# Kernel optimization log

Measured on AMD Instinct MI355X. Metric: run time of the kernel, lower is better.

The kernel has to match this reference:

```python
import math
import jax, jax.numpy as jnp
from jax import lax

D_MODEL = 1024
BATCH = 16
SEQ = 2048
DEPTH = 2

N_EVEN = (DEPTH + 1) // 2
N_ODD = DEPTH // 2
EPS = 1e-6
RET_HEADS = 4
RET_HEAD_DIM = D_MODEL // 8
RET_WIDTH = RET_HEADS * RET_HEAD_DIM
RET_CHUNK = 128
ROPE_BASE = 10000.0
LRU_WIDTH = D_MODEL // 2
LRU_BLOCKS = 4
LRU_BLOCK_DIM = LRU_WIDTH // LRU_BLOCKS
CONV_WIDTH = 4
LRU_C = 8.0
IN_EVEN_WIDTH = 4 * RET_WIDTH + 2 * LRU_WIDTH
S5_GROUP = 16
S5_GROUPS = D_MODEL // S5_GROUP
S5_STATE = 64
S5_CHUNK = 128
DT_MIN = 0.001
DT_MAX = 0.1
D_FF = 2816


def rmsnorm(x, g):
    xf = x.astype(jnp.float32)
    y = xf * lax.rsqrt(jnp.mean(xf * xf, axis=-1, keepdims=True) + EPS)
    return (y * g.astype(jnp.float32)).astype(x.dtype)


def swiglu(x, w1, w3, w2):
    return (jax.nn.silu(x @ w1) * (x @ w3)) @ w2


def rope(x):
    S, Dh = x.shape[1], x.shape[-1]
    half = Dh // 2
    inv = ROPE_BASE ** (-jnp.arange(half, dtype=jnp.float32) / half)
    ang = jnp.arange(S, dtype=jnp.float32)[:, None] * inv[None, :]
    cos = jnp.cos(ang)[None, :, None, :]
    sin = jnp.sin(ang)[None, :, None, :]
    x1, x2 = x[..., :half], x[..., half:]
    return jnp.concatenate([x1 * cos - x2 * sin, x1 * sin + x2 * cos], axis=-1)


def retention_chunkwise(q, k, v):
    B_, S, H, Dh = q.shape
    C = RET_CHUNK
    N = S // C
    q = rope(q)
    k = rope(k) * (Dh ** -0.5)
    log_gamma = jnp.log1p(-jnp.power(2.0, -5.0 - jnp.arange(H, dtype=jnp.float32)))
    pos = jnp.arange(C, dtype=jnp.float32)
    diff = pos[:, None] - pos[None, :]
    decay = jnp.where(diff >= 0, jnp.exp(log_gamma[:, None, None] * jnp.maximum(diff, 0.0)), 0.0)
    qc = q.reshape(B_, N, C, H, Dh)
    kc = k.reshape(B_, N, C, H, Dh)
    vc = v.reshape(B_, N, C, H, Dh)
    scores = jnp.einsum('bnihd,bnjhd->bhnij', qc, kc) * decay[None, :, None, :, :]
    intra = jnp.einsum('bhnij,bnjhd->bnihd', scores, vc)
    k_decay = jnp.exp(log_gamma[:, None] * (C - 1.0 - pos)[None, :])
    kv = jnp.einsum('bnjhd,hj,bnjhe->nbhde', kc, k_decay, vc)
    chunk_decay = jnp.exp(log_gamma * C)[None, :, None, None]

    def step(R, kv_n):
        return R * chunk_decay + kv_n, R

    _, R_prev = lax.scan(step, jnp.zeros((B_, H, Dh, Dh), jnp.float32), kv)
    q_decay = jnp.exp(log_gamma[:, None] * (pos + 1.0)[None, :])
    cross = jnp.einsum('bnihd,hi,nbhde->bnihe', qc, q_decay, R_prev)
    return (intra + cross).reshape(B_, S, H, Dh)


def head_layernorm(x, g):
    mu = jnp.mean(x, axis=-1, keepdims=True)
    var = jnp.mean(jnp.square(x - mu), axis=-1, keepdims=True)
    y = (x - mu) * lax.rsqrt(var + EPS)
    B_, S, H, Dh = x.shape
    return y.reshape(B_, S, H * Dh) * g.astype(jnp.float32)


def causal_depthwise_conv(x, w, b):
    K = w.shape[0]
    S = x.shape[1]
    xp = jnp.pad(x, ((0, 0), (K - 1, 0), (0, 0)))
    out = b
    for tap in range(K):
        out = out + xp[:, tap:tap + S, :] * w[tap]
    return out


def rg_lru(x, w_a, b_a, w_i, b_i, lam):
    B_, S, W = x.shape
    xb = x.reshape(B_, S, LRU_BLOCKS, LRU_BLOCK_DIM)
    r = jax.nn.sigmoid(jnp.einsum('bsgi,gio->bsgo', xb, w_a.astype(jnp.float32)).reshape(B_, S, W) + b_a.astype(jnp.float32))
    i = jax.nn.sigmoid(jnp.einsum('bsgi,gio->bsgo', xb, w_i.astype(jnp.float32)).reshape(B_, S, W) + b_i.astype(jnp.float32))
    log_a = -LRU_C * r * jax.nn.softplus(-lam.astype(jnp.float32))
    a = jnp.exp(log_a)
    mult = jnp.sqrt(-jnp.expm1(2.0 * log_a))
    bx = mult * i * x

    def comb(c1, c2):
        a1, b1 = c1
        a2, b2 = c2
        return a1 * a2, a2 * b1 + b2

    _, h = lax.associative_scan(comb, (a, bx), axis=1)
    return h


def s5_ssm(u, lam_re, lam_im, log_dt, b_re, b_im, c_re, c_im, d):
    B_, S, H = u.shape
    G, P = lam_re.shape
    L = S5_CHUNK
    N = S // L
    lam_re = lam_re.astype(jnp.float32)
    lam_im = lam_im.astype(jnp.float32)
    dt = jnp.exp(log_dt.astype(jnp.float32))[:, None]
    mag = jnp.exp(lam_re * dt)
    lbar_re = mag * jnp.cos(lam_im * dt)
    lbar_im = mag * jnp.sin(lam_im * dt)
    den = lam_re * lam_re + lam_im * lam_im
    nr = lbar_re - 1.0
    ni = lbar_im
    f_re = ((nr * lam_re + ni * lam_im) / den)[..., None]
    f_im = ((ni * lam_re - nr * lam_im) / den)[..., None]
    b_re = b_re.astype(jnp.float32)
    b_im = b_im.astype(jnp.float32)
    bbar_re = f_re * b_re - f_im * b_im
    bbar_im = f_re * b_im + f_im * b_re
    c_re = c_re.astype(jnp.float32)
    c_im = c_im.astype(jnp.float32)
    a_re = jnp.broadcast_to(lbar_re, (B_, L, G, P))
    a_im = jnp.broadcast_to(lbar_im, (B_, L, G, P))
    uc = jnp.swapaxes(u.reshape(B_, N, L, G, S5_GROUP), 0, 1)

    def comb(c1, c2):
        ar1, ai1, br1, bi1 = c1
        ar2, ai2, br2, bi2 = c2
        return (ar1 * ar2 - ai1 * ai2,
                ar1 * ai2 + ai1 * ar2,
                ar2 * br1 - ai2 * bi1 + br2,
                ar2 * bi1 + ai2 * br1 + bi2)

    def chunk_step(h0, u_n):
        h0_re, h0_im = h0
        bu_re = jnp.einsum('blgc,gpc->blgp', u_n, bbar_re)
        bu_im = jnp.einsum('blgc,gpc->blgp', u_n, bbar_im)
        p_re, p_im, hl_re, hl_im = lax.associative_scan(comb, (a_re, a_im, bu_re, bu_im), axis=1)
        h_re = hl_re + p_re * h0_re[:, None] - p_im * h0_im[:, None]
        h_im = hl_im + p_re * h0_im[:, None] + p_im * h0_re[:, None]
        y = jnp.einsum('blgp,gcp->blgc', h_re, c_re) - jnp.einsum('blgp,gcp->blgc', h_im, c_im)
        return (h_re[:, -1], h_im[:, -1]), y

    h_init = (jnp.zeros((B_, G, P), jnp.float32), jnp.zeros((B_, G, P), jnp.float32))
    _, y = lax.scan(chunk_step, h_init, uc)
    y = jnp.swapaxes(y, 0, 1).reshape(B_, S, H)
    return y + d.astype(jnp.float32) * u


def even_mixer(h, w_in, w_out, ret_norm_g, conv_w, conv_b, w_a, b_a, w_i, b_i, lam):
    B_, S, _ = h.shape
    proj = (h @ w_in).astype(jnp.float32)
    q, k, v, g_ret, x_lru, g_lru = jnp.split(
        proj, [RET_WIDTH, 2 * RET_WIDTH, 3 * RET_WIDTH, 4 * RET_WIDTH, 4 * RET_WIDTH + LRU_WIDTH], axis=-1)
    shp = (B_, S, RET_HEADS, RET_HEAD_DIM)
    ret = retention_chunkwise(q.reshape(shp), k.reshape(shp), v.reshape(shp))
    ret = head_layernorm(ret, ret_norm_g) * jax.nn.silu(g_ret)
    xc = causal_depthwise_conv(x_lru, conv_w.astype(jnp.float32), conv_b.astype(jnp.float32))
    lru = rg_lru(xc, w_a, b_a, w_i, b_i, lam) * jax.nn.gelu(g_lru)
    merged = jnp.concatenate([ret, lru], axis=-1).astype(h.dtype)
    return merged @ w_out


def odd_mixer(h, lam_re, lam_im, log_dt, b_re, b_im, c_re, c_im, d, glu_w_a, glu_w_b):
    y = s5_ssm(h.astype(jnp.float32), lam_re, lam_im, log_dt, b_re, b_im, c_re, c_im, d)
    y = jax.nn.gelu(y).astype(h.dtype)
    return (y @ glu_w_a) * jax.nn.sigmoid(y @ glu_w_b)


def setup_inputs(seed: int = 0) -> dict:
    key = jax.random.key(seed)
    ks = jax.random.split(key, 32)
    f32 = jnp.float32

    def nrm(k, shape, scale):
        return jax.random.normal(k, shape, f32) * scale

    x = nrm(ks[0], (BATCH, SEQ, D_MODEL), 1.0)
    ffn_norm_g = 1.0 + nrm(ks[1], (DEPTH, 2, D_MODEL), 0.02)
    ffn_w1 = nrm(ks[2], (DEPTH, 2, D_MODEL, D_FF), D_MODEL ** -0.5)
    ffn_w3 = nrm(ks[3], (DEPTH, 2, D_MODEL, D_FF), D_MODEL ** -0.5)
    ffn_w2 = nrm(ks[4], (DEPTH, 2, D_FF, D_MODEL), D_FF ** -0.5)
    mix_norm_g = 1.0 + nrm(ks[5], (DEPTH, D_MODEL), 0.02)
    w_in_even = nrm(ks[6], (N_EVEN, D_MODEL, IN_EVEN_WIDTH), D_MODEL ** -0.5)
    w_out_even = nrm(ks[7], (N_EVEN, RET_WIDTH + LRU_WIDTH, D_MODEL), (RET_WIDTH + LRU_WIDTH) ** -0.5)
    ret_norm_g = 1.0 + nrm(ks[8], (N_EVEN, RET_WIDTH), 0.02)
    conv_w = nrm(ks[9], (N_EVEN, CONV_WIDTH, LRU_WIDTH), CONV_WIDTH ** -0.5)
    conv_b = nrm(ks[10], (N_EVEN, LRU_WIDTH), 0.01)
    lru_w_a = nrm(ks[11], (N_EVEN, LRU_BLOCKS, LRU_BLOCK_DIM, LRU_BLOCK_DIM), LRU_BLOCK_DIM ** -0.5)
    lru_b_a = nrm(ks[12], (N_EVEN, LRU_WIDTH), 0.01)
    lru_w_i = nrm(ks[13], (N_EVEN, LRU_BLOCKS, LRU_BLOCK_DIM, LRU_BLOCK_DIM), LRU_BLOCK_DIM ** -0.5)
    lru_b_i = nrm(ks[14], (N_EVEN, LRU_WIDTH), 0.01)
    a_c = jax.random.uniform(ks[15], (N_EVEN, LRU_WIDTH), f32, 0.9, 0.999)
    s = a_c ** (1.0 / LRU_C)
    lru_lambda = jnp.log(s) - jnp.log1p(-s)
    n = jnp.arange(S5_STATE, dtype=f32)
    s5_lambda_re = -0.5 + nrm(ks[16], (N_ODD, S5_GROUPS, S5_STATE), 0.01)
    s5_lambda_im = math.pi * n + nrm(ks[17], (N_ODD, S5_GROUPS, S5_STATE), 0.01)
    s5_log_dt = jax.random.uniform(ks[18], (N_ODD, S5_GROUPS), f32, math.log(DT_MIN), math.log(DT_MAX))
    s5_b_re = nrm(ks[19], (N_ODD, S5_GROUPS, S5_STATE, S5_GROUP), (2 * S5_GROUP) ** -0.5)
    s5_b_im = nrm(ks[20], (N_ODD, S5_GROUPS, S5_STATE, S5_GROUP), (2 * S5_GROUP) ** -0.5)
    s5_c_re = nrm(ks[21], (N_ODD, S5_GROUPS, S5_GROUP, S5_STATE), (2 * S5_STATE) ** -0.5)
    s5_c_im = nrm(ks[22], (N_ODD, S5_GROUPS, S5_GROUP, S5_STATE), (2 * S5_STATE) ** -0.5)
    s5_d = nrm(ks[23], (N_ODD, D_MODEL), 1.0)
    glu_w_a = nrm(ks[24], (N_ODD, D_MODEL, D_MODEL), D_MODEL ** -0.5)
    glu_w_b = nrm(ks[25], (N_ODD, D_MODEL, D_MODEL), D_MODEL ** -0.5)
    final_norm_g = 1.0 + nrm(ks[26], (D_MODEL,), 0.02)
    return {"x": x, "ffn_norm_g": ffn_norm_g, "ffn_w1": ffn_w1, "ffn_w3": ffn_w3, "ffn_w2": ffn_w2,
            "mix_norm_g": mix_norm_g, "w_in_even": w_in_even, "w_out_even": w_out_even,
            "ret_norm_g": ret_norm_g, "conv_w": conv_w, "conv_b": conv_b,
            "lru_w_a": lru_w_a, "lru_b_a": lru_b_a, "lru_w_i": lru_w_i, "lru_b_i": lru_b_i,
            "lru_lambda": lru_lambda, "s5_lambda_re": s5_lambda_re, "s5_lambda_im": s5_lambda_im,
            "s5_log_dt": s5_log_dt, "s5_b_re": s5_b_re, "s5_b_im": s5_b_im,
            "s5_c_re": s5_c_re, "s5_c_im": s5_c_im, "s5_d": s5_d,
            "glu_w_a": glu_w_a, "glu_w_b": glu_w_b, "final_norm_g": final_norm_g}


def reference(x, ffn_norm_g, ffn_w1, ffn_w3, ffn_w2, mix_norm_g, w_in_even, w_out_even,
              ret_norm_g, conv_w, conv_b, lru_w_a, lru_b_a, lru_w_i, lru_b_i, lru_lambda,
              s5_lambda_re, s5_lambda_im, s5_log_dt, s5_b_re, s5_b_im, s5_c_re, s5_c_im, s5_d,
# ... rest of the reference not shown
```

## Files before the change

### kernel.hip

```cpp
#include <hip/hip_runtime.h>
#include <hip/hip_cooperative_groups.h>
#include <cstdio>
#include <cstdint>
#include <cmath>
namespace cg = cooperative_groups;
namespace pg8 {
#define PG8_LAS __attribute__((address_space(3)))
typedef unsigned short bf16_t;
typedef short bf16x8 __attribute__((ext_vector_type(8)));
typedef float f32x4 __attribute__((ext_vector_type(4)));
typedef unsigned u32x4 __attribute__((ext_vector_type(4)));
constexpr int BM = 256, BK = 64, HALF = 128, HTB = HALF * BK * 2  , STAGE_BYTES = 8 * HTB, NXCD = 8, WGM = 8;

__host__ __device__ __forceinline__ int lds_byte(int r, int c) { const int st = (r >> 4) * 2 + (c >> 5), rr = r & 15, cc = c & 31, ob = rr * 64 + cc * 2; return st * 1024 + (ob ^ (((ob >> 9) & 1) << 5)); }
__host__ __device__ __forceinline__ void stage_rc(int b, int& R, int& C) { const int st = b / 1024, sb = b % 1024, swz = sb ^ (((sb >> 9) & 1) << 5); R = (st >> 1) * 16 + swz / 64; C = (st & 1) * 32 + (swz % 64) / 2; }
__host__ __device__ __forceinline__ int perm32(int rho) { const int n = rho >> 4, i = rho & 15; return 8 * (i >> 2) + 4 * n + (i & 3); }

struct Unit { int pm, pn; };
struct Gemm { const bf16_t* A; const bf16_t* Bt; int M, N, K; };

struct StaticOrder {
    int nM, nN, nwg, G, c;
    __host__ __device__ void init(int M, int N, int G_, int c_) { nM = M / BM; nN = N / BM; nwg = nM * nN; G = G_; c = c_; }
    __host__ __device__ bool next(int i, Unit& u) const {
        const long L = (long)i * G + c; if (L >= nwg) return false;
        int wgid = (int)L; { const int q = nwg / NXCD, r = nwg % NXCD, xcd = wgid % NXCD, off = wgid / NXCD; wgid = (xcd < r ? xcd * (q + 1) : r * (q + 1) + (xcd - r) * q) + off; }
        const int nig = WGM * nN, gid = wgid / nig, fm = gid * WGM, gsz = (nM - fm) < WGM ? (nM - fm) : WGM;
        u.pm = fm + ((wgid % nig) % gsz); u.pn = (wgid % nig) / gsz; return true;
    }
    __device__ __forceinline__ void a_ready(const Unit&) const {}
    __device__ __forceinline__ void done(const Unit&) const {}
};

__device__ __forceinline__ unsigned cvt_pk_bf16(float lo, float hi) { unsigned r; asm volatile("v_cvt_pk_bf16_f32 %0, %1, %2" : "=v"(r) : "v"(lo), "v"(hi)); return r; }
__device__ __forceinline__ u32x4 pack8(const f32x4 a, const f32x4 b) { u32x4 w; w.x = cvt_pk_bf16(a[0], a[1]); w.y = cvt_pk_bf16(a[2], a[3]); w.z = cvt_pk_bf16(b[0], b[1]); w.w = cvt_pk_bf16(b[2], b[3]); return w; }
__device__ __forceinline__ float fast_rcp(float x) { return __builtin_amdgcn_rcpf(x); }
__device__ __forceinline__ float fast_exp2(float x) { return __builtin_amdgcn_exp2f(x); }
__device__ __forceinline__ float sigmoid_f(float x) { return fast_rcp(1.0f + fast_exp2(-1.4426950409f * x)); }
__device__ __forceinline__ float silu_f(float x) { return x * sigmoid_f(x); }
__device__ __forceinline__ float gelu_tanh_f(float v) { const float u = v + 0.044715f * v * v * v; return v * sigmoid_f(1.5957691216f * u); }
__device__ __forceinline__ float row_rs(const float* ssp, int nparts, int row) {
    const f32x4* p = (const f32x4*)(ssp + (size_t)row * 32); float s = 0.f;
#pragma unroll
    for (int i = 0; i < 4; ++i) { const f32x4 v = p[i]; s += (v[0] + v[1]) + (v[2] + v[3]); }
    if (nparts > 16) {
#pragma unroll
        for (int i = 4; i < 8; ++i) { const f32x4 v = p[i]; s += (v[0] + v[1]) + (v[2] + v[3]); } }
    return 1.0f / sqrtf(s * (1.0f / 1024.0f) + 1e-6f);
}
__device__ __forceinline__ void row_rs8(float (&rs)[8], const float* ssp, int nparts, int row0) {
#pragma unroll
    for (int i = 0; i < 8; ++i) { rs[i] = row_rs(ssp, nparts, row0 + (i >> 2) * HALF + (i & 3) * 16); asm volatile("" : "+v"(rs[i]) :: "memory"); }
}

struct EpiSwiglu {
    static constexpr bool PERM = true, AFTER_DRAIN = false;
    bf16_t* O; int ldo; const float* ssp; int nparts;
    __device__ __forceinline__ void operator()(const f32x4 (&acc)[2][2][4][2], const Unit& u, int wr, int wc, int fr, int fq) const {
        const int row0 = u.pm * BM + wr * 64 + fr, col0 = u.pn * 128 + wc * 32 + 8 * fq;
        float rs8[8]; row_rs8(rs8, ssp, nparts, row0);
#pragma unroll
        for (int ai = 0; ai < 2; ++ai)
#pragma unroll
            for (int m = 0; m < 4; ++m) { const int row = row0 + ai * HALF + m * 16; const float rs = rs8[ai * 4 + m];
                f32x4 h[2];
#pragma unroll
                for (int n = 0; n < 2; ++n)
#pragma unroll
                    for (int t = 0; t < 4; ++t) { const float a = acc[ai][0][m][n][t] * rs, b = acc[ai][1][m][n][t] * rs; h[n][t] = silu_f(a) * b; }
                *(u32x4*)(O + (size_t)row * ldo + col0) = pack8(h[0], h[1]); asm volatile("" ::: "memory"); }
    }
};
struct EpiResid {
    static constexpr bool PERM = true, AFTER_DRAIN = false;
    const float* xin; float* xout; bf16_t* xb; float* ssp; float alpha;
    __device__ __forceinline__ void operator()(const f32x4 (&acc)[2][2][4][2], const Unit& u, int wr, int wc, int fr, int fq) const {
        const int row0 = u.pm * BM + wr * 64 + fr, col0 = u.pn * BM + wc * 32 + 8 * fq;
#pragma unroll
        for (int ai = 0; ai < 2; ++ai)
#pragma unroll
            for (int m = 0; m < 4; ++m) { const int row = row0 + ai * HALF + m * 16; float ss = 0.f;
#pragma unroll
                for (int bj = 0; bj < 2; ++bj) { const size_t off = (size_t)row * 1024 + col0 + bj * HALF;
                    const f32x4 o0 = *(const f32x4*)(xin + off), o1 = *(const f32x4*)(xin + off + 4);
                    const f32x4 v0 = o0 + alpha * acc[ai][bj][m][0], v1 = o1 + alpha * acc[ai][bj][m][1];
                    *(f32x4*)(xout + off) = v0; *(f32x4*)(xout + off + 4) = v1; *(u32x4*)(xb + off) = pack8(v0, v1);
                    ss += (v0[0] * v0[0] + v0[1] * v0[1]) + (v0[2] * v0[2] + v0[3] * v0[3]) + (v1[0] * v1[0] + v1[1] * v1[1]) + (v1[2] * v1[2] + v1[3] * v1[3]); }
                ss += __shfl_xor(ss, 16); ss += __shfl_xor(ss, 32);
                if (fq == 0) ssp[(size_t)row * 32 + 4 * u.pn + wc] = ss; asm volatile("" ::: "memory"); }
    }
};
struct EpiGluResid {
    static constexpr bool PERM = true, AFTER_DRAIN = false;
    const float* xin; float* xout; bf16_t* xb; float* ssp;
    __device__ __forceinline__ void operator()(const f32x4 (&acc)[2][2][4][2], const Unit& u, int wr, int wc, int fr, int fq) const {
        const int row0 = u.pm * BM + wr * 64 + fr, col0 = u.pn * 128 + wc * 32 + 8 * fq;
#pragma unroll
        for (int ai = 0; ai < 2; ++ai)
#pragma unroll
            for (int m = 0; m < 4; ++m) { const int row = row0 + ai * HALF + m * 16; const size_t off = (size_t)row * 1024 + col0;
                const f32x4 o0 = *(const f32x4*)(xin + off), o1 = *(const f32x4*)(xin + off + 4); f32x4 v0, v1;
#pragma unroll
                for (int t = 0; t < 4; ++t) { v0[t] = o0[t] + acc[ai][0][m][0][t] * sigmoid_f(acc[ai][1][m][0][t]); v1[t] = o1[t] + acc[ai][0][m][1][t] * sigmoid_f(acc[ai][1][m][1][t]); }
                *(f32x4*)(xout + off) = v0; *(f32x4*)(xout + off + 4) = v1; *(u32x4*)(xb + off) = pack8(v0, v1);
                float ss = (v0[0] * v0[0] + v0[1] * v0[1]) + (v0[2] * v0[2] + v0[3] * v0[3]) + (v1[0] * v1[0] + v1[1] * v1[1]) + (v1[2] * v1[2] + v1[3] * v1[3]);
                ss += __shfl_xor(ss, 16); ss += __shfl_xor(ss, 32);
                if (fq == 0) ssp[(size_t)row * 32 + 4 * u.pn + wc] = ss; asm volatile("" ::: "memory"); }
    }
};
struct EpiPlain {
    static constexpr bool PERM = true, AFTER_DRAIN = false;
    bf16_t* O; int ldo;
    __device__ __forceinline__ void operator()(const f32x4 (&acc)[2][2][4][2], const Unit& u, int wr, int wc, int fr, int fq) const {
        const int row0 = u.pm * BM + wr * 64 + fr, col0 = u.pn * BM + wc * 32 + 8 * fq;
#pragma unroll
        for (int ai = 0; ai < 2; ++ai)
#pragma unroll
            for (int m = 0; m < 4; ++m) { bf16_t* rowp = O + (size_t)(row0 + ai * HALF + m * 16) * ldo + col0;
#pragma unroll
                for (int bj = 0; bj < 2; ++bj) *(u32x4*)(rowp + bj * HALF) = pack8(acc[ai][bj][m][0], acc[ai][bj][m][1]); }
    }
};
__device__ __forceinline__ float lg_gamma(int h) { return h == 0 ? -0.04580368961312479f : h == 1 ? -0.02272007650008353f : h == 2 ? -0.011315313227834146f : -0.005646563141142063f; }
struct EpiRope {
    static constexpr bool PERM = true, AFTER_DRAIN = false;
    bf16_t* Q; bf16_t* K; const float* rope; const float* ssp; int nparts;
    __device__ __forceinline__ void operator()(const f32x4 (&acc)[2][2][4][2], const Unit& u, int wr, int wc, int fr, int fq) const {
        typedef unsigned u32x2 __attribute__((ext_vector_type(2)));
        const int row0 = u.pm * BM + wr * 64 + fr;
        const int head = 2 * (u.pn & 1) + (wc >> 1), jj0 = (wc & 1) * 32 + 8 * fq; bf16_t* dst = (u.pn < 2) ? Q : K;
        const float lg = lg_gamma(head);
#pragma unroll
        for (int ai = 0; ai < 2; ++ai)
#pragma unroll
            for (int m = 0; m < 4; ++m) { const int row = row0 + ai * HALF + m * 16, pos = row & 2047; const float rs = row_rs(ssp, nparts, row);
                const float sc = (u.pn < 2) ? rs * fast_exp2(lg * (float)(pos & 127)) : rs * rs * 0.08838834764831845f * fast_exp2(-lg * (float)(pos & 127));
                const f32x4* rp = (const f32x4*)(rope + ((size_t)pos * 64 + jj0) * 2);
                bf16_t* rowp = dst + (size_t)row * 512 + head * 128 + jj0;
#pragma unroll
                for (int n = 0; n < 2; ++n) { const f32x4 cs0 = rp[2 * n], cs1 = rp[2 * n + 1]; const f32x4 x1 = acc[ai][0][m][n] * sc, x2 = acc[ai][1][m][n] * sc; f32x4 o1, o2;
                    o1[0] = x1[0] * cs0[0] - x2[0] * cs0[1]; o2[0] = x1[0] * cs0[1] + x2[0] * cs0[0];
                    o1[1] = x1[1] * cs0[2] - x2[1] * cs0[3]; o2[1] = x1[1] * cs0[3] + x2[1] * cs0[2];
                    o1[2] = x1[2] * cs1[0] - x2[2] * cs1[1]; o2[2] = x1[2] * cs1[1] + x2[2] * cs1[0];
                    o1[3] = x1[3] * cs1[2] - x2[3] * cs1[3]; o2[3] = x1[3] * cs1[3] + x2[3] * cs1[2];
                    u32x2 w1, w2; w1.x = cvt_pk_bf16(o1[0], o1[1]); w1.y = cvt_pk_bf16(o1[2], o1[3]); w2.x = cvt_pk_bf16(o2[0], o2[1]); w2.y = cvt_pk_bf16(o2[2], o2[3]);
                    *(u32x2*)(rowp + 4 * n) = w1; *(u32x2*)(rowp + 64 + 4 * n) = w2; asm volatile("" ::: "memory"); } }
    }
};
struct EpiScaled {
    static constexpr bool PERM = true, AFTER_DRAIN = false;
    bf16_t* O; int ldo; const float* ssp; int nparts;
    __device__ __forceinline__ void operator()(const f32x4 (&acc)[2][2][4][2], const Unit& u, int wr, int wc, int fr, int fq) const {
        const int row0 = u.pm * BM + wr * 64 + fr, col0 = u.pn * BM + wc * 32 + 8 * fq;
#pragma unroll
        for (int ai = 0; ai < 2; ++ai)
#pragma unroll
            for (int m = 0; m < 4; ++m) { const int row = row0 + ai * HALF + m * 16; const float rs = row_rs(ssp, nparts, row); bf16_t* rowp = O + (size_t)row * ldo + col0;
#pragma unroll
                for (int bj = 0; bj < 2; ++bj) *(u32x4*)(rowp + bj * HALF) = pack8(acc[ai][bj][m][0] * rs, acc[ai][bj][m][1] * rs);
                asm volatile("" ::: "memory"); }
    }
};
template <class Epi, class Sched, bool ALIGN_EPI = false, bool SP2 = false>
__device__ __forceinline__ void gemm_phase(PG8_LAS unsigned char* lds, const Gemm g, const Sched& S, const Epi& E) {
    int tid_ = threadIdx.x; asm volatile("" : "+v"(tid_));
    const int tid = tid_, wid = __builtin_amdgcn_readfirstlane(tid >> 6), lane = tid & 63, wr = wid >> 2, wc = wid & 3, fr = lane & 15, fq = lane >> 4;
    const int K = g.K, nt = K / BK;
    unsigned voffA[2], voffB[2];
#pragma unroll
    for (int i = 0; i < 2; ++i) { int R, C; stage_rc(tid * 16 + i * 8192, R, C); const int Rb = Epi::PERM ? ((R & ~31) + perm32(R & 31)) : R;
        voffA[i] = (unsigned)(R * K + C) * 2u; voffB[i] = (unsigned)(Rb * K + C) * 2u; }
    const size_t kstep = (size_t)(BK * 2);
    const size_t hstep = (size_t)HALF * K * 2;
    const size_t tstep = 2 * hstep;
    const unsigned ldsw = (unsigned)wid * 1024u;
    const int aoff = lds_byte(wr * 64 + fr, fq * 8), boff = lds_byte(wc * 32 + fr, fq * 8);
#define PG8_SA(b, h) (((b) * 2 + (h)) * HTB)
#define PG8_SB(b, h) ((4 + (b) * 2 + (h)) * HTB)
#define PG8_STAGE(bufoff, gbase, voff) do { _Pragma("unroll") for (int _i = 0; _i < 2; ++_i) \
        __builtin_amdgcn_global_load_lds((const unsigned*)((const char*)(gbase) + (voff)[_i]), (PG8_LAS unsigned*)(lds + (bufoff) + ldsw + _i * 8192), 16, 0, 0); } while (0)
#define PG8_LDA(dst, b, h) do { _Pragma("unroll") for (int m = 0; m < 4; ++m) _Pragma("unroll") for (int k = 0; k < 2; ++k) dst[m][k] = *(const PG8_LAS bf16x8*)(lds + PG8_SA(b, h) + aoff + m * 2048 + k * 1024); } while (0)
#define PG8_LDB(dst, b, h) do { _Pragma("unroll") for (int n = 0; n < 2; ++n) _Pragma("unroll") for (int k = 0; k < 2; ++k) dst[n][k] = *(const PG8_LAS bf16x8*)(lds + PG8_SB(b, h) + boff + n * 2048 + k * 1024); } while (0)
#define PG8_MMA(ai, bj, At, Bt) do { __builtin_amdgcn_s_setprio(1); _Pragma("unroll") for (int m = 0; m < 4; ++m) _Pragma("unroll") for (int n = 0; n < 2; ++n) _Pragma("unroll") for (int k = 0; k < 2; ++k) \
        acc[ai][bj][m][n] = __builtin_amdgcn_mfma_f32_16x16x32_bf16(Bt[n][k], At[m][k], acc[ai][bj][m][n], 0, 0, 0); __builtin_amdgcn_s_setprio(0); } while (0)
#define PG8_WAIT_V(n) asm volatile("s_waitcnt vmcnt(" #n ")" ::: "memory")
#define PG8_WAIT_L(n) asm volatile("s_waitcnt lgkmcnt(" #n ")" ::: "memory")
#define PG8_BAR __builtin_amdgcn_s_barrier()
#define PG8_SCHED __builtin_amdgcn_sched_barrier(0)
    Unit cur, nxt; int ui = 0;
    if (!S.next(0, cur)) return;
    f32x4 acc[2][2][4][2];
#pragma unroll
    for (int a = 0; a < 2; ++a)
#pragma unroll
        for (int b = 0; b < 2; ++b)
#pragma unroll
            for (int m = 0; m < 4; ++m)
#pragma unroll
// ... 67 lines not shown
    }
    PG8_WAIT_V(0);
    if constexpr (!ALIGN_EPI) { if (wr == 0) PG8_BAR; }
    PG8_BAR;
    if constexpr (Epi::AFTER_DRAIN) { E.fused(acc, cur, wr, wc, fr, fq, lds, wid, lane); S.done(cur); }
#undef PG8_SA
#undef PG8_SB
#undef PG8_STAGE
#undef PG8_LDA
#undef PG8_LDB
#undef PG8_MMA
#undef PG8_WAIT_V
#undef PG8_WAIT_L
#undef PG8_BAR
#undef PG8_SCHED
}
}

#define GAS __attribute__((address_space(1)))
#define LAS __attribute__((address_space(3)))
typedef unsigned short bf16;
typedef unsigned v4u __attribute__((ext_vector_type(4)));
typedef unsigned v2u __attribute__((ext_vector_type(2)));
typedef float f32x4 __attribute__((ext_vector_type(4)));
typedef float f32x2 __attribute__((ext_vector_type(2)));
typedef float f32x16 __attribute__((ext_vector_type(16)));
typedef short bf16x8 __attribute__((ext_vector_type(8)));
#define LDS_WAIT() asm volatile("s_waitcnt lgkmcnt(0)" ::: "memory")
using pg8::cvt_pk_bf16; using pg8::pack8; using pg8::sigmoid_f; using pg8::silu_f; using pg8::gelu_tanh_f; using pg8::row_rs; using pg8::fast_exp2;

#ifndef PHM
#define PHM 255
#endif
#ifndef MK_PER_PHASE
#define MK_PER_PHASE 0
#endif
constexpr int NWAVES = 8;
constexpr int BATCH = 16, SEQ = 2048, D = 1024, FF = 2816, TOK = BATCH * SEQ;
constexpr int NPH = 15;
constexpr size_t MiB = 1u << 20;
constexpr size_t WS_W13 = 1 * MiB;
constexpr size_t WS_W2 = 45 * MiB;
constexpr size_t WS_WIN = 67 * MiB;
constexpr size_t WS_WV = 72 * MiB;
constexpr size_t WS_WOUT = 73 * MiB;
constexpr size_t WS_WGLU = 75 * MiB;
constexpr size_t WS_WLRU = 79 * MiB;
constexpr size_t WS_ROPE = 80 * MiB;
constexpr size_t WS_SSP = 81 * MiB;
constexpr size_t WS_XB = 96 * MiB;
constexpr size_t WS_R1 = 160 * MiB;
constexpr size_t WS_Q = WS_R1, WS_K = WS_R1 + 32 * MiB, WS_VT = WS_R1 + 64 * MiB, WS_G = WS_R1 + 96 * MiB;
constexpr size_t WS_MRG = 352 * MiB;
constexpr size_t WS_END = 416 * MiB;
constexpr int LDS_BYTES = 135168;

__device__ __forceinline__ unsigned f2bf(float f) { unsigned u = __builtin_bit_cast(unsigned, f); return (u + 0x7fffu + ((u >> 16) & 1u)) >> 16; }
__device__ __forceinline__ unsigned pk2(float lo, float hi) { return f2bf(lo) | (f2bf(hi) << 16); }
__device__ __forceinline__ float bf_lo(unsigned w) { return __builtin_bit_cast(float, w << 16); }
__device__ __forceinline__ float bf_hi(unsigned w) { return __builtin_bit_cast(float, w & 0xffff0000u); }
__device__ __forceinline__ float bf1(bf16 h) { return __builtin_bit_cast(float, (unsigned)h << 16); }
__device__ __forceinline__ float wave_sum(float v) {
#pragma unroll
    for (int o = 1; o < 64; o <<= 1) v += __shfl_xor(v, o);
    return v;
}
// ... 218 lines not shown
    const size_t tokb = (size_t)b * SEQ;
    f32x4 nx0, nx1; float nrs;
    { const size_t tok = tokb + tr; nx0 = *(const f32x4*)(x + tok * D + 16 * g + 8 * hh); nx1 = *(const f32x4*)(x + tok * D + 16 * g + 8 * hh + 4); nrs = row_rs(ssp, 16, (int)tok); }
    for (int blk = 0; blk < 64; ++blk) {
        f32x4 u0 = nx0 * nrs * gm0, u1 = nx1 * nrs * gm1;
        if (blk + 1 < 64) { const size_t tok = tokb + 32 * (blk + 1) + tr; nx0 = *(const f32x4*)(x + tok * D + 16 * g + 8 * hh); nx1 = *(const f32x4*)(x + tok * D + 16 * g + 8 * hh + 4); nrs = row_rs(ssp, 16, (int)tok); }
        *(LAS f32x4*)(U + tr * 16 + 8 * hh) = u0; *(LAS f32x4*)(U + tr * 16 + 8 * hh + 4) = u1;
        const pg8::u32x4 uw = pack8(u0, u1); const bf16x8 uf = __builtin_bit_cast(bf16x8, uw);
#pragma unroll
        for (int q = 0; q < 4; ++q) { f32x16 d;
#pragma unroll
            for (int r = 0; r < 16; ++r) d[r] = 0.f;
            d = __builtin_amdgcn_mfma_f32_32x32x16_bf16(uf, bfr[q], d, 0, 0, 0);
#pragma unroll
            for (int r = 0; r < 16; ++r) BU[((r & 3) + 8 * (r >> 2) + 4 * hh) * 128 + 32 * q + tr] = d[r]; }
        LDS_WAIT(); asm volatile("" ::: "memory");
#pragma unroll
        for (int t = 0; t < 32; ++t) { const f32x2 bu = *(const LAS f32x2*)(BU + t * 128 + 2 * lane);
            const float nr = lr * hre - li * him + bu[0], ni = lr * him + li * hre + bu[1]; hre = nr; him = ni;
            *(LAS unsigned*)(Hh + t * 272 + 4 * lane) = cvt_pk_bf16(nr, ni); }
        LDS_WAIT(); asm volatile("" ::: "memory");
        const int c = lane & 15, kq = lane >> 4;
#pragma unroll
        for (int tf = 0; tf < 2; ++tf) { f32x4 y = (f32x4){0.f, 0.f, 0.f, 0.f};
#pragma unroll
            for (int kk = 0; kk < 4; ++kk) { const bf16x8 hf = *(const LAS bf16x8*)(Hh + (16 * tf + c) * 272 + (32 * kk + 8 * kq) * 2); y = mfma16(hf, cfr[kk], y); }
#pragma unroll
            for (int r = 0; r < 4; ++r) { const int t = 16 * tf + 4 * kq + r; const float uu = U[t * 16 + c]; const float yv = y[r] + dch * uu;
                YS[(tokb + 32 * blk + t) * 1024 + 16 * g + c] = (bf16)f2bf(gelu_tanh_f(yv)); } }
        LDS_WAIT(); asm volatile("" ::: "memory");
    }
}

template <int ph> __device__ __forceinline__ void phase_body(LAS unsigned char* lds) {
    int tid = threadIdx.x; asm volatile("" : "+v"(tid));
    const int lane = tid & 63, wave = __builtin_amdgcn_readfirstlane(tid >> 6);
    const int G_ = gridDim.x, bx = blockIdx.x;
    const int gw = bx * NWAVES + wave, NGW = G_ * NWAVES;
    KArgP ap = (KArgP)__builtin_amdgcn_kernarg_segment_ptr(); asm volatile("" : "+s"(ap));
    unsigned char* ws = ap->ws;
    float* X = ap->out;
    bf16* XB = (bf16*)(ws + WS_XB); float* SSP = (float*)(ws + WS_SSP); bf16* HID = (bf16*)(ws + WS_R1); bf16* MRG = (bf16*)(ws + WS_MRG);
    (void)gw; (void)NGW; (void)lane; (void)X; (void)XB; (void)SSP; (void)HID; (void)MRG;
        if constexpr (ph == 0 && (PHM & 1)) { p0_prologue(ap, lds, gw, NGW, wave, lane); }
        else if constexpr ((PHM & 2) && (ph == 1 || ph == 6 || ph == 8 || ph == 12)) {
            const int l = ph == 1 ? 0 : ph == 6 ? 1 : ph == 8 ? 2 : 3;
            pg8::Gemm g{XB, (const bf16*)(ws + WS_W13) + (size_t)l * 5632 * 1024, TOK, 5632, D}; pg8::StaticOrder S; S.init(TOK, 5632, G_, bx);
            pg8::EpiSwiglu E{HID, FF, SSP, ph == 12 ? 32 : 16};
            pg8::gemm_phase<pg8::EpiSwiglu, pg8::StaticOrder, true, true>(lds, g, S, E);
        }
        else if constexpr ((PHM & 4) && (ph == 2 || ph == 7 || ph == 9 || ph == 13 || ph == 5)) {
            const int l = ph == 2 ? 0 : ph == 7 ? 1 : ph == 9 ? 2 : 3;
            pg8::Gemm g; g.M = TOK; g.N = D;
            if (ph == 5) { g.A = MRG; g.Bt = (const bf16*)(ws + WS_WOUT); g.K = D; } else { g.A = HID; g.Bt = (const bf16*)(ws + WS_W2) + (size_t)l * 1024 * FF; g.K = FF; }
            pg8::StaticOrder S; S.init(TOK, D, G_, bx);
            pg8::EpiResid E{ph == 2 ? ap->in[0] : X, X, XB, SSP, ph == 5 ? 1.0f : 0.5f};
            pg8::gemm_phase<pg8::EpiResid, pg8::StaticOrder, true, true>(lds, g, S, E);
        }
        else if constexpr ((PHM & 8) && ph == 3) {
            { pg8::Gemm g{XB, (const bf16*)(ws + WS_WIN), TOK, 1024, D}; pg8::StaticOrder S; S.init(TOK, 1024, G_, bx);
              pg8::EpiRope E{(bf16*)(ws + WS_Q), (bf16*)(ws + WS_K), (const float*)(ws + WS_ROPE), SSP, 16};
              pg8::gemm_phase<pg8::EpiRope, pg8::StaticOrder, true, true>(lds, g, S, E); }
            { pg8::Gemm g{XB, (const bf16*)(ws + WS_WIN) + (size_t)1024 * 1024, TOK, 1536, D}; pg8::StaticOrder S; S.init(TOK, 1536, G_, bx);
              pg8::EpiScaled E{(bf16*)(ws + WS_G), 1536, SSP, 16};
              pg8::gemm_phase<pg8::EpiScaled, pg8::StaticOrder, true, true>(lds, g, S, E); }
            { pg8::Gemm g{(const bf16*)(ws + WS_WV), XB, 512, TOK, D}; pg8::StaticOrder S; S.init(512, TOK, G_, bx);
              pg8::EpiPlain E{(bf16*)(ws + WS_VT), TOK};
              pg8::gemm_phase<pg8::EpiPlain, pg8::StaticOrder, true, true>(lds, g, S, E); }
        }
        else if constexpr ((PHM & 16) && ph == 4) {
#ifndef NO_RET
            for (int i = 0; i < 2; ++i) { const int bh = bx >> 2, pp = bx & 3, p = i == 0 ? pp : 7 - pp;
                ret_unit(bh >> 2, bh & 3, p, (const bf16*)(ws + WS_Q), (const bf16*)(ws + WS_K), (const bf16*)(ws + WS_VT), (const bf16*)(ws + WS_G), ap->in[8], MRG, lds, tid, wave, lane); }
#endif
#ifndef NO_LRU
            lru_unit(bx >> 4, (bx >> 2) & 3, bx & 3, (const bf16*)(ws + WS_G), (const bf16*)(ws + WS_WLRU), ap->in[9], ap->in[10], ap->in[12], ap->in[14], ap->in[15], MRG, lds, tid, wave, lane);
#endif
        }
        else if constexpr ((PHM & 32) && ph == 10) {
            if (wave < 4) { const int unit = bx * 4 + wave; s5_unit(unit >> 6, unit & 63, ap, X, SSP, MRG, lds + wave * S5_WLDS, lane); }
        }
        else if constexpr ((PHM & 64) && ph == 11) {
            pg8::Gemm g{MRG, (const bf16*)(ws + WS_WGLU), TOK, 2048, D}; pg8::StaticOrder S; S.init(TOK, 2048, G_, bx);
            pg8::EpiGluResid E{X, X, XB, SSP};
            pg8::gemm_phase<pg8::EpiGluResid, pg8::StaticOrder, true, true>(lds, g, S, E);
        }
        else if constexpr ((PHM & 128) && ph == 14) {
            const float* gf = ap->in[26];
            for (int m = gw; m < TOK; m += NGW) { const float rs = row_rs(SSP, 16, m); f32x4* xr = (f32x4*)(X + (size_t)m * D) + lane; const f32x4* gr = (const f32x4*)gf + lane;
#pragma unroll
                for (int j = 0; j < 4; ++j) xr[64 * j] = xr[64 * j] * rs * gr[64 * j]; }
        }
}
__global__ void __launch_bounds__(NWAVES * 64, 2) mega_fwd(Args a_) {
    extern __shared__ __attribute__((aligned(16))) unsigned char lds_raw[];
    LAS unsigned char* lds = (LAS unsigned char*)lds_raw;
    cg::grid_group grid = cg::this_grid();
    const int ph_lo = a_.ph_lo, ph_hi = a_.ph_hi;
#define PHASE(k) if (ph_lo <= (k) && (k) < ph_hi) { phase_body<k>(lds); if ((k) + 1 < ph_hi) grid.sync(); }
    PHASE(0) PHASE(1) PHASE(2) PHASE(3) PHASE(4) PHASE(5) PHASE(6) PHASE(7) PHASE(8) PHASE(9) PHASE(10) PHASE(11) PHASE(12) PHASE(13) PHASE(14)
#undef PHASE
}

extern "C" void kernel_launch(void* const* d_in, const int* in_sizes, int n_in, void* d_out, int out_size, void* d_ws, size_t ws_size, hipStream_t stream) {
    static int grid = 0;
    if (grid == 0) {
        if (n_in != 27 || in_sizes[0] != TOK * D || out_size != TOK * D || ws_size < WS_END) { fprintf(stderr, "kernel_launch: unexpected shapes (n_in %d, in0 %d, out %d, ws %zu)\n", n_in, n_in > 0 ? in_sizes[0] : -1, out_size, ws_size); grid = -1; return; }
        int dev = 0, cus = 0, per_cu = 0;
        (void)hipGetDevice(&dev); (void)hipDeviceGetAttribute(&cus, hipDeviceAttributeMultiprocessorCount, dev);
        if (hipFuncSetAttribute((const void*)mega_fwd, hipFuncAttributeMaxDynamicSharedMemorySize, LDS_BYTES) != hipSuccess) { fprintf(stderr, "kernel_launch: hipFuncSetAttribute failed\n"); grid = -1; return; }
        if (hipOccupancyMaxActiveBlocksPerMultiprocessor(&per_cu, (const void*)mega_fwd, NWAVES * 64, LDS_BYTES) != hipSuccess || per_cu < 1) { fprintf(stderr, "kernel_launch: occupancy query says %d blocks per CU\n", per_cu); per_cu = 1; }
        (void)hipGetLastError();
        grid = cus * 1;
    }
    if (grid < 0) return;
    Args a{};
    for (int i = 0; i < 27; ++i) a.in[i] = (const float*)d_in[i];
    a.out = (float*)d_out; a.ws = (unsigned char*)d_ws;
#if MK_PER_PHASE
    for (int ph = 0; ph < NPH; ++ph) { a.ph_lo = ph; a.ph_hi = ph + 1; hipLaunchKernelGGL(mega_fwd, dim3(grid), dim3(NWAVES * 64), LDS_BYTES, stream, a); }
#else
    a.ph_lo = 0; a.ph_hi = NPH;
    void* params[] = {&a};
    const hipError_t e = hipLaunchCooperativeKernel((const void*)mega_fwd, dim3(grid), dim3(NWAVES * 64), params, LDS_BYTES, stream);
    if (e != hipSuccess) fprintf(stderr, "kernel_launch: cooperative launch failed: %s (grid %d)\n", hipGetErrorString(e), grid);
#endif
}
```

Baseline: 4.090 ms.

## Replace cooperative grid.sync with hierarchical per-XCD atomic barrier between phases

Adds a two-level barrier: workgroups first arrive on a per-XCD counter, then one representative per XCD arrives on a top-level counter, with generation counters and spin timeouts. This replaces grid.sync between the 15 phases and is meant to cut barrier latency and cross-die atomic traffic. It also batches the RMS-scale loads in the rope and scaled epilogues, drops some compiler memory fences, and passes tid explicitly. The change adds a memset of the workspace header on every launch and relies on the spin timeout to avoid deadlock, which could silently break synchronization.

```diff
diff --git a/kernel.hip b/kernel.hip
--- a/kernel.hip
+++ b/kernel.hip
@@ -50,7 +50,10 @@
 }
 __device__ __forceinline__ void row_rs8(float (&rs)[8], const float* ssp, int nparts, int row0) {
 #pragma unroll
-    for (int i = 0; i < 8; ++i) { rs[i] = row_rs(ssp, nparts, row0 + (i >> 2) * HALF + (i & 3) * 16); asm volatile("" : "+v"(rs[i]) :: "memory"); }
+    for (int h = 0; h < 2; ++h) {
+#pragma unroll
+        for (int i = 0; i < 4; ++i) rs[4 * h + i] = row_rs(ssp, nparts, row0 + h * HALF + i * 16);
+        asm volatile("" : "+v"(rs[4 * h]), "+v"(rs[4 * h + 1]), "+v"(rs[4 * h + 2]), "+v"(rs[4 * h + 3]) :: "memory"); }
 }
 
 struct EpiSwiglu {
@@ -68,7 +71,7 @@
                 for (int n = 0; n < 2; ++n)
 #pragma unroll
                     for (int t = 0; t < 4; ++t) { const float a = acc[ai][0][m][n][t] * rs, b = acc[ai][1][m][n][t] * rs; h[n][t] = silu_f(a) * b; }
-                *(u32x4*)(O + (size_t)row * ldo + col0) = pack8(h[0], h[1]); asm volatile("" ::: "memory"); }
+                *(u32x4*)(O + (size_t)row * ldo + col0) = pack8(h[0], h[1]); }
     }
 };
 struct EpiResid {
@@ -87,7 +90,7 @@
                     *(f32x4*)(xout + off) = v0; *(f32x4*)(xout + off + 4) = v1; *(u32x4*)(xb + off) = pack8(v0, v1);
                     ss += (v0[0] * v0[0] + v0[1] * v0[1]) + (v0[2] * v0[2] + v0[3] * v0[3]) + (v1[0] * v1[0] + v1[1] * v1[1]) + (v1[2] * v1[2] + v1[3] * v1[3]); }
                 ss += __shfl_xor(ss, 16); ss += __shfl_xor(ss, 32);
-                if (fq == 0) ssp[(size_t)row * 32 + 4 * u.pn + wc] = ss; asm volatile("" ::: "memory"); }
+                if (fq == 0) ssp[(size_t)row * 32 + 4 * u.pn + wc] = ss; if (m == 3) asm volatile("" ::: "memory"); }
     }
 };
 struct EpiGluResid {
@@ -105,7 +108,7 @@
                 *(f32x4*)(xout + off) = v0; *(f32x4*)(xout + off + 4) = v1; *(u32x4*)(xb + off) = pack8(v0, v1);
                 float ss = (v0[0] * v0[0] + v0[1] * v0[1]) + (v0[2] * v0[2] + v0[3] * v0[3]) + (v1[0] * v1[0] + v1[1] * v1[1]) + (v1[2] * v1[2] + v1[3] * v1[3]);
                 ss += __shfl_xor(ss, 16); ss += __shfl_xor(ss, 32);
-                if (fq == 0) ssp[(size_t)row * 32 + 4 * u.pn + wc] = ss; asm volatile("" ::: "memory"); }
+                if (fq == 0) ssp[(size_t)row * 32 + 4 * u.pn + wc] = ss; if (m == 3) asm volatile("" ::: "memory"); }
     }
 };
 struct EpiPlain {
@@ -130,10 +133,11 @@
         const int row0 = u.pm * BM + wr * 64 + fr;
         const int head = 2 * (u.pn & 1) + (wc >> 1), jj0 = (wc & 1) * 32 + 8 * fq; bf16_t* dst = (u.pn < 2) ? Q : K;
         const float lg = lg_gamma(head);
+        float rs8[8]; row_rs8(rs8, ssp, nparts, row0);
 #pragma unroll
         for (int ai = 0; ai < 2; ++ai)
 #pragma unroll
-            for (int m = 0; m < 4; ++m) { const int row = row0 + ai * HALF + m * 16, pos = row & 2047; const float rs = row_rs(ssp, nparts, row);
+            for (int m = 0; m < 4; ++m) { const int row = row0 + ai * HALF + m * 16, pos = row & 2047; const float rs = rs8[4 * ai + m];
                 const float sc = (u.pn < 2) ? rs * fast_exp2(lg * (float)(pos & 127)) : rs * rs * 0.08838834764831845f * fast_exp2(-lg * (float)(pos & 127));
                 const f32x4* rp = (const f32x4*)(rope + ((size_t)pos * 64 + jj0) * 2);
                 bf16_t* rowp = dst + (size_t)row * 512 + head * 128 + jj0;
@@ -144,7 +148,7 @@
                     o1[2] = x1[2] * cs1[0] - x2[2] * cs1[1]; o2[2] = x1[2] * cs1[1] + x2[2] * cs1[0];
                     o1[3] = x1[3] * cs1[2] - x2[3] * cs1[3]; o2[3] = x1[3] * cs1[3] + x2[3] * cs1[2];
                     u32x2 w1, w2; w1.x = cvt_pk_bf16(o1[0], o1[1]); w1.y = cvt_pk_bf16(o1[2], o1[3]); w2.x = cvt_pk_bf16(o2[0], o2[1]); w2.y = cvt_pk_bf16(o2[2], o2[3]);
-                    *(u32x2*)(rowp + 4 * n) = w1; *(u32x2*)(rowp + 64 + 4 * n) = w2; asm volatile("" ::: "memory"); } }
+                    *(u32x2*)(rowp + 4 * n) = w1; *(u32x2*)(rowp + 64 + 4 * n) = w2; } if (m & 1) asm volatile("" ::: "memory"); }
     }
 };
 struct EpiScaled {
@@ -152,18 +156,18 @@
     bf16_t* O; int ldo; const float* ssp; int nparts;
     __device__ __forceinline__ void operator()(const f32x4 (&acc)[2][2][4][2], const Unit& u, int wr, int wc, int fr, int fq) const {
         const int row0 = u.pm * BM + wr * 64 + fr, col0 = u.pn * BM + wc * 32 + 8 * fq;
+        float rs8[8]; row_rs8(rs8, ssp, nparts, row0);
 #pragma unroll
         for (int ai = 0; ai < 2; ++ai)
 #pragma unroll
-            for (int m = 0; m < 4; ++m) { const int row = row0 + ai * HALF + m * 16; const float rs = row_rs(ssp, nparts, row); bf16_t* rowp = O + (size_t)row * ldo + col0;
-#pragma unroll
-                for (int bj = 0; bj < 2; ++bj) *(u32x4*)(rowp + bj * HALF) = pack8(acc[ai][bj][m][0] * rs, acc[ai][bj][m][1] * rs);
-                asm volatile("" ::: "memory"); }
+            for (int m = 0; m < 4; ++m) { const int row = row0 + ai * HALF + m * 16; const float rs = rs8[4 * ai + m]; bf16_t* rowp = O + (size_t)row * ldo + col0;
+#pragma unroll
+                for (int bj = 0; bj < 2; ++bj) *(u32x4*)(rowp + bj * HALF) = pack8(acc[ai][bj][m][0] * rs, acc[ai][bj][m][1] * rs); }
     }
 };
 template <class Epi, class Sched, bool ALIGN_EPI = false, bool SP2 = false>
-__device__ __forceinline__ void gemm_phase(PG8_LAS unsigned char* lds, const Gemm g, const Sched& S, const Epi& E) {
-    int tid_ = threadIdx.x; asm volatile("" : "+v"(tid_));
+__device__ __forceinline__ void gemm_phase(PG8_LAS unsigned char* lds, const Gemm g, const Sched& S, const Epi& E, int tid_in) {
+    int tid_ = tid_in; asm volatile("" : "+v"(tid_));
     const int tid = tid_, wid = __builtin_amdgcn_readfirstlane(tid >> 6), lane = tid & 63, wr = wid >> 2, wc = wid & 3, fr = lane & 15, fq = lane >> 4;
     const int K = g.K, nt = K / BK;
     unsigned voffA[2], voffB[2];
@@ -297,6 +301,9 @@
 #ifndef PHM
 #define PHM 255
 #endif
+#ifndef PROBE_DUPM
+#define PROBE_DUPM 0
+#endif
 #ifndef MK_PER_PHASE
 #define MK_PER_PHASE 0
 #endif
@@ -581,9 +588,78 @@
     }
 }
 
-template <int ph> __device__ __forceinline__ void phase_body(LAS unsigned char* lds) {
-    int tid = threadIdx.x; asm volatile("" : "+v"(tid));
-    const int lane = tid & 63, wave = __builtin_amdgcn_readfirstlane(tid >> 6);
+#define XB_TMO      128
+#define XB_XCNT(j)  (256  + 64 * (j))
+#define XB_XSUB(j)  (1280 + 64 * (j))
+#define XB_XGEN(j)  (2304 + 64 * (j))
+#define XB_TOP      3328
+#define XB_TOPGEN   3392
+#define XCD_BAR_WORDS 3456
+#define XB_SPIN_CAP (1u << 18)
+
+__device__ __forceinline__ unsigned xb_ld(unsigned* p)              { return __hip_atomic_load(p, __ATOMIC_RELAXED, __HIP_MEMORY_SCOPE_AGENT); }
+__device__ __forceinline__ unsigned xb_add(unsigned* p, unsigned v) { return __hip_atomic_fetch_add(p, v, __ATOMIC_RELAXED, __HIP_MEMORY_SCOPE_AGENT); }
+__device__ __forceinline__ unsigned xb_xcc_id() { return (unsigned)__builtin_amdgcn_s_getreg((3 << 11) | 20) & 0xFu; }
+#define XB_SPIN(cond, bar) do { unsigned _sp = 0; while (cond) { __builtin_amdgcn_s_sleep(1); \
+    if ((++_sp & 255u) == 0u) { if (xb_ld(&(bar)[XB_TMO])) break; if (_sp > XB_SPIN_CAP) { atomicAdd(&(bar)[XB_TMO], 1u); break; } } } } while (0)
+
+struct XcdBarrier {
+    unsigned* bar; unsigned x;
+    volatile LAS unsigned* st;
+};
+
+__device__ __forceinline__ XcdBarrier xcd_barrier_post(unsigned* bar, volatile LAS unsigned* st, int tid) {
+    XcdBarrier b; b.bar = bar; b.x = xb_xcc_id(); b.st = st;
+    if (tid == 0) (void)xb_add(&bar[XB_XCNT(b.x)], 1u);
+    return b;
+}
+__device__ __forceinline__ void xcd_barrier_complete(unsigned* bar, unsigned x, unsigned& nloc, unsigned& nx) {
+    const unsigned G = gridDim.x * gridDim.y * gridDim.z;
+    unsigned sum, cnt, mine, sp = 0u;
+    for (;;) {
+        sum = 0u; cnt = 0u; mine = 0u;
+#pragma unroll
+        for (unsigned j = 0; j < 16; ++j) { const unsigned c = xb_ld(&bar[XB_XCNT(j)]); sum += c; cnt += (c > 0u) ? 1u : 0u; mine = (j == x) ? c : mine; }
+        if (sum == G) break;
+        __builtin_amdgcn_s_sleep(1);
+        if ((++sp & 255u) == 0u) { if (xb_ld(&bar[XB_TMO])) break; if (sp > XB_SPIN_CAP) { atomicAdd(&bar[XB_TMO], 1u); break; } }
+    }
+    nloc = mine > 0u ? mine : 1u; nx = cnt > 0u ? cnt : 1u;
+}
+
+__device__ __forceinline__ void xcd_barrier(const XcdBarrier& b, int tid) {
+    asm volatile("s_waitcnt vmcnt(0)" ::: "memory");
+    __syncthreads();
+    if (tid == 0) {
+        unsigned* bar = b.bar;
+        __builtin_amdgcn_s_waitcnt(0);
+        unsigned nloc = b.st[0], nx = b.st[1];
+        if (nloc == 0u) { xcd_barrier_complete(bar, b.x, nloc, nx); b.st[0] = nloc; b.st[1] = nx; }
+        const unsigned old = xb_add(&bar[XB_XSUB(b.x)], 1u);
+        const unsigned gen = old / nloc;
+        if (old + 1u == (gen + 1u) * nloc) {
+            __builtin_amdgcn_fence(__ATOMIC_RELEASE, "agent");
+            asm volatile("s_waitcnt vmcnt(0)" ::: "memory");
+            const unsigned og = xb_add(&bar[XB_TOP], 1u);
+            const unsigned tg = og / nx;
+            if (og + 1u == (tg + 1u) * nx) xb_add(&bar[XB_TOPGEN], 1u);
+            else XB_SPIN(xb_ld(&bar[XB_TOPGEN]) == tg, bar);
+            __builtin_amdgcn_fence(__ATOMIC_ACQUIRE, "agent");
+            xb_add(&bar[XB_XGEN(b.x)], 1u);
+            asm volatile("s_waitcnt vmcnt(0)" ::: "memory");
+        } else {
+            XB_SPIN(xb_ld(&bar[XB_XGEN(b.x)]) == gen, bar);
+            __builtin_amdgcn_fence(__ATOMIC_ACQUIRE, "agent");
+            asm volatile("s_waitcnt vmcnt(0)" ::: "memory");
+        }
+    }
+    __syncthreads();
+}
+
+__device__ __forceinline__ int lane_id() { return (int)__builtin_amdgcn_mbcnt_hi(~0u, __builtin_amdgcn_mbcnt_lo(~0u, 0u)); }
+template <int ph> __device__ __forceinline__ void phase_body(LAS unsigned char* lds, int wave) {
+    int lane_ = lane_id(); asm volatile("" : "+v"(lane_));
+    const int lane = lane_, tid = wave * 64 + lane;
     const int G_ = gridDim.x, bx = blockIdx.x;
     const int gw = bx * NWAVES + wave, NGW = G_ * NWAVES;
     KArgP ap = (KArgP)__builtin_amdgcn_kernarg_segment_ptr(); asm volatile("" : "+s"(ap));
@@ -596,7 +672,7 @@
             const int l = ph == 1 ? 0 : ph == 6 ? 1 : ph == 8 ? 2 : 3;
             pg8::Gemm g{XB, (const bf16*)(ws + WS_W13) + (size_t)l * 5632 * 1024, TOK, 5632, D}; pg8::StaticOrder S; S.init(TOK, 5632, G_, bx);
             pg8::EpiSwiglu E{HID, FF, SSP, ph == 12 ? 32 : 16};
-            pg8::gemm_phase<pg8::EpiSwiglu, pg8::StaticOrder, true, true>(lds, g, S, E);
+            pg8::gemm_phase<pg8::EpiSwiglu, pg8::StaticOrder, true, true>(lds, g, S, E, tid);
         }
         else if constexpr ((PHM & 4) && (ph == 2 || ph == 7 || ph == 9 || ph == 13 || ph == 5)) {
             const int l = ph == 2 ? 0 : ph == 7 ? 1 : ph == 9 ? 2 : 3;
@@ -604,18 +680,18 @@
             if (ph == 5) { g.A = MRG; g.Bt = (const bf16*)(ws + WS_WOUT); g.K = D; } else { g.A = HID; g.Bt = (const bf16*)(ws + WS_W2) + (size_t)l * 1024 * FF; g.K = FF; }
             pg8::StaticOrder S; S.init(TOK, D, G_, bx);
             pg8::EpiResid E{ph == 2 ? ap->in[0] : X, X, XB, SSP, ph == 5 ? 1.0f : 0.5f};
-            pg8::gemm_phase<pg8::EpiResid, pg8::StaticOrder, true, true>(lds, g, S, E);
+            pg8::gemm_phase<pg8::EpiResid, pg8::StaticOrder, true, true>(lds, g, S, E, tid);
         }
         else if constexpr ((PHM & 8) && ph == 3) {
             { pg8::Gemm g{XB, (const bf16*)(ws + WS_WIN), TOK, 1024, D}; pg8::StaticOrder S; S.init(TOK, 1024, G_, bx);
               pg8::EpiRope E{(bf16*)(ws + WS_Q), (bf16*)(ws + WS_K), (const float*)(ws + WS_ROPE), SSP, 16};
-              pg8::gemm_phase<pg8::EpiRope, pg8::StaticOrder, true, true>(lds, g, S, E); }
+              pg8::gemm_phase<pg8::EpiRope, pg8::StaticOrder, true, true>(lds, g, S, E, tid); }
             { pg8::Gemm g{XB, (const bf16*)(ws + WS_WIN) + (size_t)1024 * 1024, TOK, 1536, D}; pg8::StaticOrder S; S.init(TOK, 1536, G_, bx);
               pg8::EpiScaled E{(bf16*)(ws + WS_G), 1536, SSP, 16};
-              pg8::gemm_phase<pg8::EpiScaled, pg8::StaticOrder, true, true>(lds, g, S, E); }
+              pg8::gemm_phase<pg8::EpiScaled, pg8::StaticOrder, true, true>(lds, g, S, E, tid); }
             { pg8::Gemm g{(const bf16*)(ws + WS_WV), XB, 512, TOK, D}; pg8::StaticOrder S; S.init(512, TOK, G_, bx);
               pg8::EpiPlain E{(bf16*)(ws + WS_VT), TOK};
-              pg8::gemm_phase<pg8::EpiPlain, pg8::StaticOrder, true, true>(lds, g, S, E); }
+              pg8::gemm_phase<pg8::EpiPlain, pg8::StaticOrder, true, true>(lds, g, S, E, tid); }
         }
         else if constexpr ((PHM & 16) && ph == 4) {
 #ifndef NO_RET
@@ -632,7 +708,7 @@
         else if constexpr ((PHM & 64) && ph == 11) {
             pg8::Gemm g{MRG, (const bf16*)(ws + WS_WGLU), TOK, 2048, D}; pg8::StaticOrder S; S.init(TOK, 2048, G_, bx);
             pg8::EpiGluResid E{X, X, XB, SSP};
-            pg8::gemm_phase<pg8::EpiGluResid, pg8::StaticOrder, true, true>(lds, g, S, E);
+            pg8::gemm_phase<pg8::EpiGluResid, pg8::StaticOrder, true, true>(lds, g, S, E, tid);
         }
         else if constexpr ((PHM & 128) && ph == 14) {
             const float* gf = ap->in[26];
@@ -646,9 +722,17 @@
     LAS unsigned char* lds = (LAS unsigned char*)lds_raw;
     cg::grid_group grid = cg::this_grid();
     const int ph_lo = a_.ph_lo, ph_hi = a_.ph_hi;
-#define PHASE(k) if (ph_lo <= (k) && (k) < ph_hi) { phase_body<k>(lds); if ((k) + 1 < ph_hi) grid.sync(); }
+    const int wave = __builtin_amdgcn_readfirstlane((int)(threadIdx.x >> 6));
+    volatile LAS unsigned* bst = (volatile LAS unsigned*)(lds + 131072 + 4000);
+    { const int t0 = wave * 64 + lane_id(); if (t0 < 2) bst[t0] = 0u; }
+    __syncthreads();
+    XcdBarrier bar = xcd_barrier_post((unsigned*)a_.ws, bst, wave * 64 + lane_id());
+    if (ph_hi - ph_lo > 1) grid.sync();
+#define SEAM(k) xcd_barrier(bar, wave * 64 + lane_id())
+#define PHASE(k) if (ph_lo <= (k) && (k) < ph_hi) { if ((PROBE_DUPM >> (k)) & 1) { phase_body<k>(lds, wave); xcd_barrier(bar, wave * 64 + lane_id()); } phase_body<k>(lds, wave); if ((k) + 1 < ph_hi) SEAM(k); }
     PHASE(0) PHASE(1) PHASE(2) PHASE(3) PHASE(4) PHASE(5) PHASE(6) PHASE(7) PHASE(8) PHASE(9) PHASE(10) PHASE(11) PHASE(12) PHASE(13) PHASE(14)
 #undef PHASE
+#undef SEAM
 }
 
 extern "C" void kernel_launch(void* const* d_in, const int* in_sizes, int n_in, void* d_out, int out_size, void* d_ws, size_t ws_size, hipStream_t stream) {
@@ -663,6 +747,7 @@
         grid = cus * 1;
     }
     if (grid < 0) return;
+    (void)hipMemsetAsync(d_ws, 0, 16384, stream);
     Args a{};
     for (int i = 0; i < 27; ++i) a.in[i] = (const float*)d_in[i];
     a.out = (float*)d_out; a.ws = (unsigned char*)d_ws;
```

Result: faster. 3.889 ms (-4.9%).
